# Kernel optimization log

Hardware: AMD Instinct MI355X
Metric: run time of the kernel (lower is better)

## Reference

```python
import jax
import jax.numpy as jnp
from jax import lax

D_MODEL = 1024
BATCH = 4
SEQ = 8192
DEPTH = 2

N_GROUPS = 4
GROUP_WIDTH = D_MODEL // N_GROUPS
D_MIX = N_GROUPS * GROUP_WIDTH
HEAD_DIM = 64
CHUNK = 64
EPS = 1e-6
MASK_VALUE = -1e30
MIN_POS = 1e-30

HA = GROUP_WIDTH // HEAD_DIM
DK_A = HEAD_DIM
DV_A = HEAD_DIM
HB = GROUP_WIDTH // HEAD_DIM
DK_B = HEAD_DIM // 2
DV_B = HEAD_DIM
GLA_GATE_RANK = 16
GLA_GATE_NORMALIZER = 16.0
HC = GROUP_WIDTH // HEAD_DIM
MLA_Q_RANK = 256
MLA_KV_RANK = 128
MLA_NOPE = 64
MLA_ROPE = 32
MLA_V = HEAD_DIM
ROPE_THETA = 10000.0
Q_BLOCK = 128
HD = GROUP_WIDTH // HEAD_DIM
DK_D = HEAD_DIM
DV_D = HEAD_DIM
GDN_CONV = 4
D_FF = 2816
FFN_CONV = 3

IN_SPLITS = (
    HA * DK_A, HA * DK_A, HA * DV_A, HA * DV_A,
    HB * DK_B, HB * DK_B, HB * DV_B, GLA_GATE_RANK, HB * DV_B,
    MLA_Q_RANK, MLA_KV_RANK, MLA_ROPE,
    HD * DK_D, HD * DK_D, HD * DV_D, HD, HD, HD * DV_D,
)
D_IN = sum(IN_SPLITS)


def rms_norm(x, g):
    xf = x.astype(jnp.float32)
    y = xf * lax.rsqrt(jnp.mean(xf * xf, axis=-1, keepdims=True) + EPS)
    return (y * g).astype(x.dtype)


def l2_norm(x):
    xf = x.astype(jnp.float32)
    return xf * lax.rsqrt(jnp.sum(xf * xf, axis=-1, keepdims=True) + EPS)


def heads(t, h, d):
    return t.reshape(t.shape[:-1] + (h, d))


def split_columns(z):
    out = []
    start = 0
    for w in IN_SPLITS:
        out.append(z[..., start:start + w])
        start += w
    return out


def causal_dwconv(x, w):
    k, c = w.shape
    return lax.conv_general_dilated(
        x, w[:, None, :].astype(x.dtype), window_strides=(1,), padding=[(k - 1, 0)],
        dimension_numbers=('NWC', 'WIO', 'NWC'), feature_group_count=c)


def rope_tables(s):
    inv = ROPE_THETA ** (-jnp.arange(0, MLA_ROPE, 2, dtype=jnp.float32) / MLA_ROPE)
    ang = jnp.arange(s, dtype=jnp.float32)[:, None] * inv[None, :]
    return jnp.cos(ang), jnp.sin(ang)


def apply_rope(x, cos, sin):
    xf = x.astype(jnp.float32)
    x1, x2 = xf[..., :MLA_ROPE // 2], xf[..., MLA_ROPE // 2:]
    return jnp.concatenate([x1 * cos - x2 * sin, x2 * cos + x1 * sin], axis=-1).astype(x.dtype)


def chunk_gla(q, k, v, log_f):
    bsz, s, h, dk = q.shape
    dv = v.shape[-1]
    n = s // CHUNK

    def to_chunks(t):
        return t.astype(jnp.float32).reshape(bsz, n, CHUNK, h, t.shape[-1]).transpose(1, 0, 3, 2, 4)

    qc, kc, vc, gc = to_chunks(q), to_chunks(k), to_chunks(v), to_chunks(log_f)
    bc = jnp.cumsum(gc, axis=3)
    causal = jnp.tril(jnp.ones((CHUNK, CHUNK), bool))[:, :, None]

    def step(state, inp):
        q_, k_, v_, b_ = inp
        diff = b_[:, :, :, None, :] - b_[:, :, None, :, :]
        decay = jnp.where(causal, jnp.exp(jnp.where(causal, diff, 0.0)), 0.0)
        attn = jnp.einsum('bhid,bhjd,bhijd->bhij', q_, k_, decay)
        b_last = b_[:, :, -1, :]
        o = (jnp.einsum('bhij,bhjv->bhiv', attn, v_)
             + jnp.einsum('bhid,bhdv->bhiv', q_ * jnp.exp(b_), state))
        state = (jnp.exp(b_last)[..., None] * state
                 + jnp.einsum('bhjd,bhjv->bhdv', k_ * jnp.exp(b_last[:, :, None, :] - b_), v_))
        return state, o

    s0 = jnp.zeros((bsz, h, dk, dv), jnp.float32)
    _, o = lax.scan(step, s0, (qc, kc, vc, bc))
    return o.transpose(1, 0, 3, 2, 4).reshape(bsz, s, h, dv)


def chunk_gated_delta(q, k, v, beta, log_g):
    bsz, s, h, dk = q.shape
    dv = v.shape[-1]
    n = s // CHUNK

    def to_chunks(t):
        t = t.astype(jnp.float32).reshape((bsz, n, CHUNK, h) + t.shape[3:])
        return jnp.moveaxis(t, (1, 3), (0, 2))

    qc, kc, vc = to_chunks(q), to_chunks(k), to_chunks(v)
    bt, gc = to_chunks(beta), to_chunks(log_g)
    b = jnp.cumsum(gc, axis=-1)
    incl = jnp.tril(jnp.ones((CHUNK, CHUNK), bool))
    strict = jnp.tril(jnp.ones((CHUNK, CHUNK), bool), -1)
    diff = b[..., :, None] - b[..., None, :]
    lmask = jnp.where(incl, jnp.exp(jnp.where(incl, diff, 0.0)), 0.0)
    kb = kc * bt[..., None]
    m = jnp.where(strict, jnp.einsum('nbhid,nbhjd->nbhij', kb, kc) * lmask, 0.0)
    eye = jnp.eye(CHUNK, dtype=jnp.float32)
    rhs = jnp.concatenate([vc * bt[..., None], kb * jnp.exp(b)[..., None]], axis=-1)
    sol = lax.linalg.triangular_solve(m + eye, rhs, left_side=True, lower=True, unit_diagonal=True)
    u, w = sol[..., :dv], sol[..., dv:]
    a_qk = jnp.einsum('nbhid,nbhjd->nbhij', qc, kc) * lmask

    def step(state, inp):
        q_, k_, u_, w_, a_, b_ = inp
        v_new = u_ - jnp.einsum('bhcd,bhdv->bhcv', w_, state)
        o = (jnp.einsum('bhcd,bhdv->bhcv', q_ * jnp.exp(b_)[..., None], state)
             + jnp.einsum('bhij,bhjv->bhiv', a_, v_new))
        b_last = b_[..., -1:]
        state = (jnp.exp(b_last)[..., None] * state
                 + jnp.einsum('bhcd,bhcv->bhdv', k_ * jnp.exp(b_last - b_)[..., None], v_new))
        return state, o

    s0 = jnp.zeros((bsz, h, dk, dv), jnp.float32)
    _, o = lax.scan(step, s0, (qc, kc, u, w, a_qk, b))
    return jnp.moveaxis(o, (0, 2), (1, 3)).reshape(bsz, s, h, dv)


def mla_attention(q_nope, q_rope, k_nope, k_rope, v):
    bsz, s, h, _ = q_nope.shape
    nb = s // Q_BLOCK
    scale = (MLA_NOPE + MLA_ROPE) ** -0.5
    key_pos = jnp.arange(s)

    def blocks(t):
        return jnp.moveaxis(t.reshape((bsz, nb, Q_BLOCK) + t.shape[2:]), 1, 0)

    def attend(args):
        qn, qr, blk = args
        sc = (jnp.einsum('bqhd,bkhd->bhqk', qn, k_nope)
              + jnp.einsum('bqhd,bkd->bhqk', qr, k_rope)).astype(jnp.float32) * scale
        q_pos = blk * Q_BLOCK + jnp.arange(Q_BLOCK)
        mask = key_pos[None, :] <= q_pos[:, None]
        p = jax.nn.softmax(jnp.where(mask, sc, MASK_VALUE), axis=-1)
        return jnp.einsum('bhqk,bkhv->bqhv', p.astype(v.dtype), v)

    o = lax.map(attend, (blocks(q_nope), blocks(q_rope), jnp.arange(nb)))
    return jnp.moveaxis(o, 0, 1).reshape(bsz, s, h, v.shape[-1])


def hgrn_lower_bounds(lb_logits):
    p = jax.nn.softmax(lb_logits.astype(jnp.float32), axis=0)
    return jnp.cumsum(p, axis=0) - p[0]


def hgrn2_mixer(q, f_logit, i, g, lb, norm_g):
    dtype = q.dtype
    zf = f_logit.astype(jnp.float32)
    f = lb + (1.0 - lb) * jax.nn.sigmoid(zf)
    log_f = jnp.log(jnp.maximum(f, MIN_POS))
    k = (1.0 - lb) * jax.nn.sigmoid(-zf)
    qh = heads(jax.nn.silu(q), HA, DK_A) * DK_A ** -0.5
    o = chunk_gla(qh, heads(k, HA, DK_A), heads(i, HA, DV_A), heads(log_f, HA, DK_A))
    o = rms_norm(o, norm_g) * jax.nn.sigmoid(heads(g, HA, DV_A).astype(jnp.float32))
    return o.reshape(o.shape[:2] + (HA * DV_A,)).astype(dtype)


def gla_mixer(q, k, v, gate_code, g, w_gk2, b_gk, norm_g):
    dtype = q.dtype
    log_gk = jax.nn.log_sigmoid((gate_code @ w_gk2 + b_gk).astype(jnp.float32)) / GLA_GATE_NORMALIZER
    o = chunk_gla(heads(q, HB, DK_B) * DK_B ** -0.5, heads(k, HB, DK_B), heads(v, HB, DV_B),
                  heads(log_gk, HB, DK_B))
    o = rms_norm(o, norm_g) * jax.nn.silu(heads(g, HB, DV_B).astype(jnp.float32))
    return o.reshape(o.shape[:2] + (HB * DV_B,)).astype(dtype)


def mla_mixer(c_q, c_kv, k_rope, q_norm_g, w_uq, kv_norm_g, w_ukv, cos, sin):
    dtype = c_q.dtype
    q = heads(rms_norm(c_q, q_norm_g) @ w_uq, HC, MLA_NOPE + MLA_ROPE)
    kv = heads(rms_norm(c_kv, kv_norm_g) @ w_ukv, HC, MLA_NOPE + MLA_V)
    q_nope = q[..., :MLA_NOPE]
    q_rope = apply_rope(q[..., MLA_NOPE:], cos[:, None, :], sin[:, None, :])
    k_nope, v = kv[..., :MLA_NOPE], kv[..., MLA_NOPE:]
    k_rope = apply_rope(k_rope, cos, sin)
    o = mla_attention(q_nope, q_rope, k_nope, k_rope, v)
    return o.reshape(o.shape[:2] + (HC * MLA_V,)).astype(dtype)


def gdn_mixer(q, k, v, beta_logit, a, z, conv_w, a_log, dt_bias, norm_g):
    dtype = q.dtype
    qkv = jax.nn.silu(causal_dwconv(jnp.concatenate([q, k, v], axis=-1), conv_w))
    qd = l2_norm(heads(qkv[..., :HD * DK_D], HD, DK_D)) * DK_D ** -0.5
    kd = l2_norm(heads(qkv[..., HD * DK_D:2 * HD * DK_D], HD, DK_D))
    vd = heads(qkv[..., 2 * HD * DK_D:], HD, DV_D)
    beta = jax.nn.sigmoid(beta_logit.astype(jnp.float32))
    log_g = -jnp.exp(a_log.astype(jnp.float32)) * jax.nn.softplus(a.astype(jnp.float32) + dt_bias)
    o = chunk_gated_delta(qd, kd, vd, beta, log_g)
    o = rms_norm(o, norm_g) * jax.nn.silu(heads(z, HD, DV_D).astype(jnp.float32))
    return o.reshape(o.shape[:2] + (HD * DV_D,)).astype(dtype)


def conv_glu_ffn(h, w_gate, w_up, conv_w, w_down):
    gate = causal_dwconv(h @ w_gate, conv_w)
    return (jax.nn.gelu(gate, approximate=True) * (h @ w_up)) @ w_down


def setup_inputs(seed: int = 0) -> dict:
    key = jax.random.key(seed)
    ks = jax.random.split(key, 26)

    def nrm(k, shape, scale):
        return jax.random.normal(k, shape, jnp.float32) * scale

    def gain(k, shape):
        return 1.0 + 0.1 * jax.random.normal(k, shape, jnp.float32)

    dt = jnp.exp(jax.random.uniform(ks[19], (DEPTH, HD), jnp.float32,
                                    jnp.log(1e-3), jnp.log(1e-1)))
    return {
        'x': jax.random.normal(ks[0], (BATCH, SEQ, D_MODEL), jnp.float32),
        'w_in': nrm(ks[1], (DEPTH, D_MODEL, D_IN), D_MODEL ** -0.5),
        'w_out': nrm(ks[2], (DEPTH, D_MIX, D_MODEL), D_MIX ** -0.5),
        'pre_mix_g': gain(ks[3], (DEPTH, D_MODEL)),
        'post_mix_g': gain(ks[4], (DEPTH, D_MODEL)),
        'pre_ffn_g': gain(ks[5], (DEPTH, D_MODEL)),
        'post_ffn_g': gain(ks[6], (DEPTH, D_MODEL)),
        'hgrn_lb_logits': nrm(ks[7], (DEPTH, HA * DK_A), 1.0),
        'hgrn_norm_g': gain(ks[8], (DEPTH, DV_A)),
        'gla_w_gk2': nrm(ks[9], (DEPTH, GLA_GATE_RANK, HB * DK_B), GLA_GATE_RANK ** -0.5),
        'gla_b_gk': nrm(ks[10], (DEPTH, HB * DK_B), 0.1),
        'gla_norm_g': gain(ks[11], (DEPTH, DV_B)),
        'mla_q_norm_g': gain(ks[12], (DEPTH, MLA_Q_RANK)),
        'mla_w_uq': nrm(ks[13], (DEPTH, MLA_Q_RANK, HC * (MLA_NOPE + MLA_ROPE)), MLA_Q_RANK ** -0.5),
# ... rest of the reference not shown
```

## Files before the change

### kernel.hip

```cpp
#include <hip/hip_runtime.h>
#include <hip/hip_cooperative_groups.h>
#include <cstdio>
#include <cstdint>
namespace cg = cooperative_groups;

#define DI __device__ __forceinline__
typedef unsigned short bf16;
typedef __attribute__((ext_vector_type(8))) short bf16x8;
typedef __attribute__((ext_vector_type(4))) short bf16x4;
typedef __attribute__((ext_vector_type(16))) float f32x16;
typedef __attribute__((ext_vector_type(4))) float f32x4;
typedef __attribute__((ext_vector_type(4))) unsigned u32x4;
typedef __attribute__((ext_vector_type(2))) unsigned u32x2;

constexpr int T_ = 32768, S_ = 8192, D_ = 1024, ZLD = 3328, FF = 2816, DIN = 3256;
constexpr float EPS = 1e-6f;
constexpr int ZA_Q = 0, ZA_F = 256, ZA_I = 512, ZA_G = 768, ZB_Q = 1024, ZB_K = 1152, ZB_V = 1280, ZB_G = 1536, ZC_Q = 1792, ZC_KV = 2048,
              ZD_Q = 2176, ZD_K = 2432, ZD_V = 2688, ZD_Z = 2944, ZC_KR = 3200, ZB_CODE = 3232, ZD_BETA = 3248, ZD_A = 3252;
constexpr size_t WIN_E = (size_t)ZLD * 1024, WOUT_E = 1024 * 1024, WGU_E = (size_t)2 * FF * 1024, WDN_E = (size_t)1024 * FF, WUQ_E = 384 * 256, WUKV_E = 512 * 128;
constexpr size_t WO_IN = 0, WO_OUT = WO_IN + WIN_E, WO_GU = WO_OUT + WOUT_E, WO_DN = WO_GU + WGU_E, WO_UQ = WO_DN + WDN_E, WO_UKV = WO_UQ + WUQ_E, WL_E = WO_UKV + WUKV_E;
constexpr size_t OFF_W = 0;
constexpr size_t OFF_CTL = OFF_W + 2 * WL_E * 2;
constexpr size_t OFF_RS = OFF_CTL + 8192;
constexpr size_t OFF_GA = OFF_RS + (size_t)T_ * 4;
// ... 513 lines not shown
      const size_t ci = ((size_t)(b * 128 + c0 + i) * 4 + h);
      u32x2 w; w.x = pk_bf16(st.x, st.y); w.y = pk_bf16(st.z, st.w);
      *(u32x2*)(UT + (ci * 64 + e) * DK + d4) = w;
      st = gg[i] * st + (f32x4){bflo(u[i].x), bfhi(u[i].x), bflo(u[i].y), bfhi(u[i].y)};
    }
  }
}

template <bool SIG>
DI void norm_gate_store(const float* obuf, bool has_add, u32x4 a0, u32x4 a1, const float* __restrict__ ng, u32x4 g0, u32x4 g1, bf16* __restrict__ mixo, int tid) {
  const int i = tid >> 2, e0 = (tid & 3) * 16;
  float o[16]; float ss = 0.f;
#pragma unroll
  for (int k = 0; k < 16; ++k) o[k] = obuf[i * 68 + e0 + k];
  if (has_add) {
#pragma unroll
    for (int k = 0; k < 4; ++k) { o[2 * k] += bflo(a0[k]); o[2 * k + 1] += bfhi(a0[k]); o[8 + 2 * k] += bflo(a1[k]); o[8 + 2 * k + 1] += bfhi(a1[k]); }
  }
#pragma unroll
  for (int k = 0; k < 16; ++k) ss += o[k] * o[k];
  ss += __shfl_xor(ss, 1); ss += __shfl_xor(ss, 2);
  const float rsv = rsqrtf(ss * (1.f / 64.f) + EPS);
  float gt[16];
#pragma unroll
  for (int k = 0; k < 4; ++k) { gt[2 * k] = bflo(g0[k]); gt[2 * k + 1] = bfhi(g0[k]); gt[8 + 2 * k] = bflo(g1[k]); gt[8 + 2 * k + 1] = bfhi(g1[k]); }
  unsigned w[8];
#pragma unroll
  for (int k = 0; k < 8; ++k) {
    float a = o[2 * k] * rsv * ng[e0 + 2 * k], b = o[2 * k + 1] * rsv * ng[e0 + 2 * k + 1];
    a *= SIG ? sigmoidf_(gt[2 * k]) : siluf_(gt[2 * k]);
    b *= SIG ? sigmoidf_(gt[2 * k + 1]) : siluf_(gt[2 * k + 1]);
    w[k] = pk_bf16(a, b);
  }
  u32x4* op = (u32x4*)(mixo + (size_t)i * 1024 + e0);
  op[0] = (u32x4){w[0], w[1], w[2], w[3]}; op[1] = (u32x4){w[4], w[5], w[6], w[7]};
}

template <int DK, bool ISA>
DI void gla_out_item(const Params& p, int l, int ci, unsigned char* lds, int tid) {
  const bf16* z = (const bf16*)(p.ws + OFF_AR + AR_Z);
  const bf16* ST = (const bf16*)(p.ws + OFF_AR + (ISA ? AR_UTA : AR_UTB));
  bf16* mix = (bf16*)(p.ws + OFF_AR + AR_MIX);
  const int h = ci & 3, t0 = (ci >> 2) * 64;
  constexpr int LDK = (DK + 8) * 2;
  float* bcl = (float*)lds;
  float* obuf = (float*)lds;
  unsigned char* qh = lds + 17408;
  unsigned char* kt = qh + 9216;
  unsigned char* qc = kt + 9216;
  unsigned char* vT = qc + 9216;
  unsigned char* stl = vT + 9216;
  unsigned char* attn = stl + 9216;
  const u32x4* gpre = (const u32x4*)(z + (size_t)(t0 + (tid >> 2)) * ZLD + (ISA ? ZA_G : ZB_G) + h * 64 + (tid & 3) * 16);
  const u32x4 gq0 = gpre[0], gq1 = gpre[1];
  bf16 vpre[16];
  {
    const int e = tid & 63, p4 = tid >> 6;
    const int vcol = (ISA ? ZA_I : ZB_V) + h * 64 + e;
#pragma unroll
    for (int jj = 0; jj < 16; ++jj) vpre[jj] = z[(size_t)(t0 + p4 * 16 + jj) * ZLD + vcol];
  }
  constexpr int NPq = 256 / DK, TPPq = 64 / NPq;
  bf16 qpre[TPPq], kpre[TPPq];
  {
    const int d = tid % DK, part = tid / DK;
#pragma unroll
    for (int jj = 0; jj < TPPq; ++jj) {
      const size_t t = (size_t)(t0 + part * TPPq + jj);
      qpre[jj] = z[t * ZLD + (ISA ? ZA_Q + h * 64 : ZB_Q + h * 32) + d];
      kpre[jj] = ISA ? (bf16)0 : z[t * ZLD + ZB_K + h * 32 + d];
    }
  }
  constexpr int CPR0 = DK / 8, NST = (64 * CPR0) / 256;
  u32x4 stpre[NST];
#pragma unroll
  for (int k = 0; k < NST; ++k) { const int id = tid + 256 * k; stpre[k] = *(const u32x4*)(ST + ((size_t)ci * 64 + id / CPR0) * DK + (id % CPR0) * 8); }
  {
    const float* bcg = (const float*)((const unsigned char*)p.out + BC_OFF + (ISA ? 0 : BC_B_OFF)) + (size_t)ci * 64 * DK;
#pragma unroll
    for (int k = 0; k < (64 * DK) / 1024; ++k) *(f32x4*)(bcl + (tid + 256 * k) * 4) = *(const f32x4*)(bcg + (tid + 256 * k) * 4);
    __syncthreads();
  }
  constexpr int NP = 256 / DK, TPP = 64 / NP;
  {
    const int d = tid % DK, part = tid / DK;
    const float lbv = gla_lb<DK, ISA>(p, l, h, d);
    const float bref = bcl[31 * DK + d];
#pragma unroll
    for (int jj = 0; jj < TPP; ++jj) {
      const int j = part * TPP + jj;
      const float kv = ISA ? gla_kval<DK, ISA>(z, t0 + j, h, d, lbv) : bf2f(kpre[jj]);
      const float qv = ISA ? siluf_(bf2f(qpre[jj])) * 0.125f : bf2f(qpre[jj]) * 0.17677669529663687f;
      const float bc = bcl[j * DK + d];
      const float dq = fminf(fmaxf(bc - bref, -80.f), 80.f);
      ((bf16*)qh)[j * (DK + 8) + d] = f2bf(qv * __expf(dq));
      ((bf16*)kt)[j * (DK + 8) + d] = f2bf(kv * __expf(-dq));
      ((bf16*)qc)[j * (DK + 8) + d] = f2bf(qv * __expf(bc));
    }
    const int e = tid & 63, p4 = tid >> 6;
#pragma unroll
    for (int jj = 0; jj < 16; ++jj) { const int j = p4 * 16 + jj; ((bf16*)vT)[e * 72 + j] = vpre[jj]; }
#pragma unroll
    for (int k = 0; k < NST; ++k) { const int id = tid + 256 * k; *(u32x4*)(stl + (id / CPR0) * LDK + (id % CPR0) * 16) = stpre[k]; }
  }
  __syncthreads();
  const int lane = tid & 63, wv = tid >> 6, wm = wv & 1, wn = wv >> 1, r = lane & 31, hh = lane >> 5;
  {
    f32x16 acc = mm32(qh + wm * 32 * LDK, LDK, kt + wn * 32 * LDK, LDK, DK / 16, zero16(), r, hh);
    const int jc = wn * 32 + r;
#pragma unroll
    for (int g = 0; g < 4; ++g)
#pragma unroll
      for (int k = 0; k < 4; ++k) {
        const int i = wm * 32 + 8 * g + 4 * hh + k;
        const float v = (jc <= i) ? acc[4 * g + k] : 0.f;
        ((bf16*)attn)[i * 72 + jc] = f2bf(v);
      }
  }
  __syncthreads();
  {
    f32x16 acc = mm32(attn + wm * 32 * 144, 144, vT + wn * 32 * 144, 144, 4, zero16(), r, hh);
    acc = mm32(qc + wm * 32 * LDK, LDK, stl + wn * 32 * LDK, LDK, DK / 16, acc, r, hh);
    const int e = wn * 32 + r;
#pragma unroll
    for (int g = 0; g < 4; ++g)
#pragma unroll
      for (int k = 0; k < 4; ++k) obuf[(wm * 32 + 8 * g + 4 * hh + k) * 68 + e] = acc[4 * g + k];
  }
  __syncthreads();
  norm_gate_store<ISA>(obuf, false, gq0, gq0, (ISA ? p.hgrn_ng : p.gla_ng) + l * 64, gq0, gq1, mix + (size_t)t0 * 1024 + (ISA ? 0 : 256) + h * 64, tid);
  __syncthreads();
}

DI void gdn_local_item(const Params& p, int l, int ci, unsigned char* lds, int tid) {
  const bf16* z = (const bf16*)(p.ws + OFF_AR + AR_Z);
  float* Ac = (float*)(p.ws + OFF_AR + AR_ACD) + (size_t)ci * 4096;
  bf16* BT = (bf16*)(p.ws + OFF_AR + AR_BTD) + (size_t)ci * 4096;
  bf16* Qeff = (bf16*)(p.ws + OFF_AR + AR_QEFF) + (size_t)ci * 4096;
  bf16* Oloc = (bf16*)(p.ws + OFF_AR + AR_OLOC) + (size_t)ci * 4096;
  const int h = ci & 3, t0 = (ci >> 2) * 64, s0 = t0 & (S_ - 1);
  float* Mf = (float*)lds;
  bf16* WT = (bf16*)lds;
  bf16* UT = (bf16*)(lds + 9216);
  float* X = (float*)(lds + 16384);
  bf16* qn = (bf16*)(lds + 16384);
  bf16* kn = qn + 64 * 72;
  bf16* vb = kn + 64 * 72;
  bf16* kbm = (bf16*)(lds + 49152);
  bf16* aqk = kbm;
  bf16* KtT = kbm + 64 * 72;
  float* sm = (float*)(lds + 49152 + 2 * 9216);
  float* betas = sm; float* bcum = sm + 64;
  const int lane = tid & 63, wv = tid >> 6;
  if (wv == 0) {
    const int t = t0 + lane;
    const float be = sigmoidf_(bf2f(z[(size_t)t * ZLD + ZD_BETA + h]));
    float lg = -__expf(p.gdn_alog[l * 4 + h]) * softplusf_(bf2f(z[(size_t)t * ZLD + ZD_A + h]) + p.gdn_dtb[l * 4 + h]);
#pragma unroll
    for (int o = 1; o < 64; o <<= 1) { const float n = __shfl_up(lg, o); if (lane >= o) lg += n; }
    betas[lane] = be; bcum[lane] = lg;
  }
  __syncthreads();
  {
    const int d = lane, j0 = wv * 16;
    const float* cw = p.gdn_conv + (size_t)l * 4 * 768;
    float qv[16], kv[16];
#pragma unroll
    for (int which = 0; which < 3; ++which) {
      const int cc = which * 256 + h * 64 + d;
      const int zc = (which == 0 ? ZD_Q : (which == 1 ? ZD_K : ZD_V)) + h * 64 + d;
      const float c0 = cw[cc], c1 = cw[768 + cc], c2 = cw[2 * 768 + cc], c3 = cw[3 * 768 + cc];
      float x0 = 0.f, x1 = 0.f, x2 = 0.f;
      if (s0 + j0 >= 3) { x0 = bf2f(z[(size_t)(t0 + j0 - 3) * ZLD + zc]); x1 = bf2f(z[(size_t)(t0 + j0 - 2) * ZLD + zc]); x2 = bf2f(z[(size_t)(t0 + j0 - 1) * ZLD + zc]); }
#pragma unroll
      for (int jj = 0; jj < 16; ++jj) {
        const float x3 = bf2f(z[(size_t)(t0 + j0 + jj) * ZLD + zc]);
        const float o = siluf_(c0 * x0 + c1 * x1 + c2 * x2 + c3 * x3);
        x0 = x1; x1 = x2; x2 = x3;
        if (which == 0) qv[jj] = o; else if (which == 1) kv[jj] = o; else vb[(j0 + jj) * 72 + d] = f2bf(o);
      }
    }
    const float bl = bcum[63];
#pragma unroll
    for (int jj = 0; jj < 16; ++jj) {
      const int j = j0 + jj;
      const float rq = rsqrtf(wave_sum(qv[jj] * qv[jj]) + EPS) * 0.125f;
      const float rk = rsqrtf(wave_sum(kv[jj] * kv[jj]) + EPS);
      const float qq = qv[jj] * rq, kk = kv[jj] * rk;
      qn[j * 72 + d] = f2bf(qq); kn[j * 72 + d] = f2bf(kk); kbm[j * 72 + d] = f2bf(kk * betas[j]);
      Qeff[j * 64 + d] = f2bf(qq * __expf(bcum[j]));
      KtT[d * 72 + j] = f2bf(kk * __expf(bl - bcum[j]));
    }
  }
  __syncthreads();
  const int wm = wv & 1, wn = wv >> 1, r = lane & 31, hh = lane >> 5;
  {
    f32x16 acc = mm32((const unsigned char*)(kbm + wm * 32 * 72), 144, (const unsigned char*)(kn + wn * 32 * 72), 144, 4, zero16(), r, hh);
    f32x16 acc2 = mm32((const unsigned char*)(qn + wm * 32 * 72), 144, (const unsigned char*)(kn + wn * 32 * 72), 144, 4, zero16(), r, hh);
    const int jc = wn * 32 + r; const float bj = bcum[jc];
    __syncthreads();
#pragma unroll
    for (int g = 0; g < 4; ++g)
#pragma unroll
      for (int k = 0; k < 4; ++k) {
        const int i = wm * 32 + 8 * g + 4 * hh + k;
        const float dec = (jc <= i) ? __expf(bcum[i] - bj) : 0.f;
        Mf[i * 64 + jc] = (jc < i) ? acc[4 * g + k] * dec : 0.f;
        aqk[i * 72 + jc] = f2bf(acc2[4 * g + k] * dec);
      }
  }
  __syncthreads();
  {
    const int c = tid & 127, j0 = (tid >> 7) * 32;
    const bf16* srcp = (c < 64) ? vb : kn;
    float xr[32];
#pragma unroll
    for (int j = 0; j < 32; ++j) { const float f = (c < 64) ? betas[j0 + j] : betas[j0 + j] * __expf(bcum[j0 + j]); xr[j] = bf2f(srcp[(j0 + j) * 72 + (c & 63)]) * f; }
    __syncthreads();
#pragma unroll
    for (int j = 0; j < 32; ++j) X[(j0 + j) * 128 + c] = xr[j];
  }
  __syncthreads();
  {
    const int g4 = lane >> 4, c16 = lane & 15;
#pragma unroll
    for (int I = 0; I < 4; ++I) {
      if (I > 0) {
        f32x4 acc0 = (f32x4){0.f, 0.f, 0.f, 0.f}, acc1 = acc0;
#pragma unroll
        for (int J = 0; J < I; ++J) {
#pragma unroll
          for (int kk = 0; kk < 4; ++kk) {
            const float av = Mf[(16 * I + c16) * 64 + 16 * J + 4 * kk + g4];
            const float b0 = X[(16 * J + 4 * kk + g4) * 128 + (2 * wv) * 16 + c16];
            const float b1 = X[(16 * J + 4 * kk + g4) * 128 + (2 * wv + 1) * 16 + c16];
            acc0 = __builtin_amdgcn_mfma_f32_16x16x4f32(av, b0, acc0, 0, 0, 0);
            acc1 = __builtin_amdgcn_mfma_f32_16x16x4f32(av, b1, acc1, 0, 0, 0);
          }
        }
#pragma unroll
        for (int r4 = 0; r4 < 4; ++r4) {
          X[(16 * I + 4 * g4 + r4) * 128 + (2 * wv) * 16 + c16] -= acc0[r4];
          X[(16 * I + 4 * g4 + r4) * 128 + (2 * wv + 1) * 16 + c16] -= acc1[r4];
        }
        __syncthreads();
      }
      if (tid < 128) {
        float x[16];
#pragma unroll
        for (int r4 = 0; r4 < 16; ++r4) x[r4] = X[(16 * I + r4) * 128 + tid];
#pragma unroll
        for (int r4 = 1; r4 < 16; ++r4) {
          const float* mr = Mf + (16 * I + r4) * 64 + 16 * I;
          float a0 = x[r4];
#pragma unroll
          for (int qb = 0; qb < (r4 + 3) / 4; ++qb) {
            const f32x4 m4 = *(const f32x4*)(mr + 4 * qb);
#pragma unroll
            for (int qq = 0; qq < 4; ++qq) if (4 * qb + qq < r4) a0 -= m4[qq] * x[4 * qb + qq];
          }
          x[r4] = a0;
        }
#pragma unroll
        for (int r4 = 0; r4 < 16; ++r4) X[(16 * I + r4) * 128 + tid] = x[r4];
      }
      __syncthreads();
    }
  }
  {
    float xr[64];
    const int c = tid & 127;
    if (tid < 128) {
#pragma unroll
      for (int j = 0; j < 64; ++j) xr[j] = X[j * 128 + c];
    }
    __syncthreads();
    if (tid < 128) {
      bf16* dst = (tid < 64 ? UT : WT) + (tid & 63) * 72;
#pragma unroll
      for (int j = 0; j < 64; j += 8) {
        u32x4 w; w.x = pk_bf16(xr[j], xr[j + 1]); w.y = pk_bf16(xr[j + 2], xr[j + 3]); w.z = pk_bf16(xr[j + 4], xr[j + 5]); w.w = pk_bf16(xr[j + 6], xr[j + 7]);
        *(u32x4*)(dst + j) = w;
      }
    }
  }
  __syncthreads();
  {
    const float bl = bcum[63];
    f32x16 a1 = mm32((const unsigned char*)(WT + wm * 32 * 72), 144, (const unsigned char*)(aqk + wn * 32 * 72), 144, 4, zero16(), r, hh);
    f32x16 a2 = mm32((const unsigned char*)(UT + wm * 32 * 72), 144, (const unsigned char*)(aqk + wn * 32 * 72), 144, 4, zero16(), r, hh);
    f32x16 a3 = mm32((const unsigned char*)(WT + wm * 32 * 72), 144, (const unsigned char*)(KtT + wn * 32 * 72), 144, 4, zero16(), r, hh);
    f32x16 a4 = mm32((const unsigned char*)(KtT + wm * 32 * 72), 144, (const unsigned char*)(UT + wn * 32 * 72), 144, 4, zero16(), r, hh);
    const int cidx = wn * 32 + r;
    const float ebl = __expf(bl);
#pragma unroll
    for (int g = 0; g < 4; ++g) {
      const int rb = wm * 32 + 8 * g + 4 * hh;
      const u32x2 qraw = *(const u32x2*)(Qeff + cidx * 64 + rb);
      u32x2 w;
      w.x = pk_bf16(bflo(qraw.x) - a1[4 * g], bfhi(qraw.x) - a1[4 * g + 1]);
      w.y = pk_bf16(bflo(qraw.y) - a1[4 * g + 2], bfhi(qraw.y) - a1[4 * g + 3]);
      *(u32x2*)(Qeff + cidx * 64 + rb) = w;
      w.x = pk_bf16(a2[4 * g], a2[4 * g + 1]); w.y = pk_bf16(a2[4 * g + 2], a2[4 * g + 3]);
      *(u32x2*)(Oloc + cidx * 64 + rb) = w;
      f32x4 av;
#pragma unroll
      for (int k = 0; k < 4; ++k) av[k] = ((rb + k) == cidx ? ebl : 0.f) - a3[4 * g + k];
      *(f32x4*)(Ac + cidx * 64 + rb) = av;
      w.x = pk_bf16(a4[4 * g], a4[4 * g + 1]); w.y = pk_bf16(a4[4 * g + 2], a4[4 * g + 3]);
      *(u32x2*)(BT + cidx * 64 + rb) = w;
    }
  }
  __syncthreads();
}

DI void gdn_scan_item(const Params& p, int b, int h, int es, unsigned char* lds, int tid) {
  const float* AcB = (const float*)(p.ws + OFF_AR + AR_ACD);
  bf16* BTB = (bf16*)(p.ws + OFF_AR + AR_BTD);
  const int lane = tid & 63, w = tid >> 6, g = lane >> 4, c16 = lane & 15;
  float* stl = (float*)lds;
  for (int i = tid; i < 2 * 16 * 68; i += 256) stl[i] = 0.f;
  __syncthreads();
  f32x4 cur = (f32x4){0.f, 0.f, 0.f, 0.f};
  f32x4 bq[4][4]; bf16 bt[4][4];
  const size_t ci0 = ((size_t)(b * 128) * 4 + h);
  const float* apb = AcB + ci0 * 4096 + (16 * w + c16) * 64 + 16 * g;
  bf16* btb = BTB + ci0 * 4096 + (es * 16 + 4 * g) * 64 + 16 * w + c16;
#pragma unroll
  for (int s4 = 0; s4 < 4; ++s4) {
#pragma unroll
    for (int k = 0; k < 4; ++k) bq[s4][k] = *(const f32x4*)(apb + (size_t)s4 * 4 * 4096 + 4 * k);
#pragma unroll
    for (int k = 0; k < 4; ++k) bt[s4][k] = btb[(size_t)s4 * 4 * 4096 + k * 64];
  }
  for (int c0 = 0; c0 < 128; c0 += 4) {
    const bool pf = (c0 + 4 < 128);
#pragma unroll
    for (int s4 = 0; s4 < 4; ++s4) {
      const int c = c0 + s4;
      const size_t co = (size_t)c * 4 * 4096;
#pragma unroll
      for (int k = 0; k < 4; ++k) btb[co + k * 64] = f2bf(cur[k]);
      const float* sc = stl + (s4 & 1) * 16 * 68;
      f32x4 aq[4];
#pragma unroll
      for (int k = 0; k < 4; ++k) aq[k] = *(const f32x4*)(sc + c16 * 68 + 16 * g + 4 * k);
      f32x4 acc[4];
      acc[0] = (f32x4){bf2f(bt[s4][0]), bf2f(bt[s4][1]), bf2f(bt[s4][2]), bf2f(bt[s4][3])};
      acc[1] = (f32x4){0.f, 0.f, 0.f, 0.f}; acc[2] = acc[1]; acc[3] = acc[1];
#pragma unroll
      for (int q = 0; q < 4; ++q)
#pragma unroll
        for (int k = 0; k < 4; ++k) acc[k] = __builtin_amdgcn_mfma_f32_16x16x4f32(aq[k][q], bq[s4][k][q], acc[k], 0, 0, 0);
      cur = (acc[0] + acc[1]) + (acc[2] + acc[3]);
      if (pf) {
#pragma unroll
        for (int k = 0; k < 4; ++k) bq[s4][k] = *(const f32x4*)(apb + co + (size_t)4 * 4 * 4096 + 4 * k);
#pragma unroll
        for (int k = 0; k < 4; ++k) bt[s4][k] = btb[co + (size_t)4 * 4 * 4096 + k * 64];
      }
      float* sn = stl + ((s4 + 1) & 1) * 16 * 68;
#pragma unroll
      for (int k = 0; k < 4; ++k) sn[(4 * g + k) * 68 + 16 * w + c16] = cur[k];
      __syncthreads();
    }
  }
}

DI void gdn_out_item(const Params& p, int l, int ci, unsigned char* lds, int tid) {
  const bf16* z = (const bf16*)(p.ws + OFF_AR + AR_Z);
  const bf16* ST = (const bf16*)(p.ws + OFF_AR + AR_BTD) + (size_t)ci * 4096;
  const bf16* Qeff = (const bf16*)(p.ws + OFF_AR + AR_QEFF) + (size_t)ci * 4096;
  const bf16* Oloc = (const bf16*)(p.ws + OFF_AR + AR_OLOC) + (size_t)ci * 4096;
  bf16* mix = (bf16*)(p.ws + OFF_AR + AR_MIX);
  const int h = ci & 3, t0 = (ci >> 2) * 64;
  float* obuf = (float*)lds;
  unsigned char* ql = lds + 17408;
  unsigned char* sl = ql + 9216;
  const u32x4* gpre = (const u32x4*)(z + (size_t)(t0 + (tid >> 2)) * ZLD + ZD_Z + h * 64 + (tid & 3) * 16);
  const u32x4 gq0 = gpre[0], gq1 = gpre[1];
  const u32x4* apre = (const u32x4*)(Oloc + (tid >> 2) * 64 + (tid & 3) * 16);
  const u32x4 aq0 = apre[0], aq1 = apre[1];
#pragma unroll
  for (int id = tid; id < 512; id += 256) {
    const int rr = id >> 3, ch = id & 7;
    *(u32x4*)(ql + rr * 144 + ch * 16) = *(const u32x4*)(Qeff + rr * 64 + ch * 8);
    *(u32x4*)(sl + rr * 144 + ch * 16) = *(const u32x4*)(ST + rr * 64 + ch * 8);
  }
  __syncthreads();
  const int lane = tid & 63, wv = tid >> 6, wm = wv & 1, wn = wv >> 1, r = lane & 31, hh = lane >> 5;
  {
    f32x16 acc = mm32(ql + wm * 32 * 144, 144, sl + wn * 32 * 144, 144, 4, zero16(), r, hh);
    const int e = wn * 32 + r;
#pragma unroll
    for (int g = 0; g < 4; ++g)
#pragma unroll
      for (int k = 0; k < 4; ++k) obuf[(wm * 32 + 8 * g + 4 * hh + k) * 68 + e] = acc[4 * g + k];
  }
  __syncthreads();
  norm_gate_store<false>(obuf, true, aq0, aq1, p.gdn_ng + l * 64, gq0, gq1, mix + (size_t)t0 * 1024 + 768 + h * 64, tid);
  __syncthreads();
}

DI void mla_proj_item(const Params& p, int l, int tile, unsigned char* lds, int tid) {
  const bf16* z = (const bf16*)(p.ws + OFF_AR + AR_Z);
  const bf16* Wl = (const bf16*)(p.ws + OFF_W) + (size_t)l * WL_E;
  const bf16* Wuq = Wl + WO_UQ;
  const bf16* Wukv = Wl + WO_UKV;
  bf16* Qg = (bf16*)(p.ws + OFF_AR + AR_Q);
  bf16* Kg = (bf16*)(p.ws + OFF_AR + AR_K);
  bf16* Vt = (bf16*)(p.ws + OFF_AR + AR_VT);
  const int t0 = tile * 64, b = t0 / S_, s0 = t0 % S_;
  unsigned char* Aq = lds;
  unsigned char* Akv = lds + 33792;
  float* rsq = (float*)(lds + 33792 + 17408);
  float* rskv = rsq + 64;
#pragma unroll
  for (int id = tid; id < 64 * 32; id += 256) { const int rr = id >> 5, ch = id & 31; *(u32x4*)(Aq + rr * 528 + ch * 16) = *(const u32x4*)(z + (size_t)(t0 + rr) * ZLD + ZC_Q + ch * 8); }
#pragma unroll
  for (int id = tid; id < 64 * 16; id += 256) { const int rr = id >> 4, ch = id & 15; *(u32x4*)(Akv + rr * 272 + ch * 16) = *(const u32x4*)(z + (size_t)(t0 + rr) * ZLD + ZC_KV + ch * 8); }
  __syncthreads();
  {
    const int rr = tid >> 2, qd = tid & 3;
    float s1 = 0.f, s2 = 0.f;
#pragma unroll
    for (int k = 0; k < 8; ++k) { const u32x4 u = *(const u32x4*)(Aq + rr * 528 + qd * 128 + k * 16);
#pragma unroll
      for (int i = 0; i < 4; ++i) { const float a = bflo(u[i]), b = bfhi(u[i]); s1 += a * a + b * b; } }
#pragma unroll
    for (int k = 0; k < 4; ++k) { const u32x4 u = *(const u32x4*)(Akv + rr * 272 + qd * 64 + k * 16);
#pragma unroll
      for (int i = 0; i < 4; ++i) { const float a = bflo(u[i]), b = bfhi(u[i]); s2 += a * a + b * b; } }
    s1 += __shfl_xor(s1, 1); s1 += __shfl_xor(s1, 2); s2 += __shfl_xor(s2, 1); s2 += __shfl_xor(s2, 2);
    if (qd == 0) { rsq[rr] = rsqrtf(s1 * (1.f / 256.f) + EPS); rskv[rr] = rsqrtf(s2 * (1.f / 128.f) + EPS); }
#pragma unroll
    for (int id = tid; id < 1024; id += 256) {
      const int m = id >> 4, i = id & 15;
      const float inv = __builtin_amdgcn_exp2f(-(float)i * (13.287712379549449f / 16.f));
      const float ang = (float)(s0 + m) * inv;
      const double rev = (double)ang * 0.15915494309189535;
      const float fr = (float)(rev - floor(rev));
      const float sn = __builtin_amdgcn_sinf(fr), cs = __builtin_amdgcn_cosf(fr);
      const float x1 = bf2f(z[(size_t)(t0 + m) * ZLD + ZC_KR + i]), x2 = bf2f(z[(size_t)(t0 + m) * ZLD + ZC_KR + 16 + i]);
      const bf16 o1 = f2bf(x1 * cs - x2 * sn), o2 = f2bf(x2 * cs + x1 * sn);
#pragma unroll
      for (int hd = 0; hd < 4; ++hd) { bf16* kp = Kg + ((size_t)(b * 4 + hd) * S_ + s0 + m) * 96; kp[64 + i] = o1; kp[80 + i] = o2; }
    }
  }
  __syncthreads();
  const int lane = tid & 63, hd = tid >> 6, r = lane & 31, hh = lane >> 5;
  const float QS = 0.10206207261596575f * 1.4426950408889634f;
  {
    f32x16 acc[3][2];
#pragma unroll
    for (int i = 0; i < 3; ++i) { acc[i][0] = zero16(); acc[i][1] = zero16(); }
#pragma unroll 4
    for (int kk = 0; kk < 16; ++kk) {
      bf16x8 af[2], bw[3];
#pragma unroll
      for (int mi = 0; mi < 2; ++mi) af[mi] = *(const bf16x8*)(Aq + (mi * 32 + r) * 528 + kk * 32 + hh * 16);
#pragma unroll
      for (int ni = 0; ni < 3; ++ni) bw[ni] = *(const bf16x8*)(Wuq + ((size_t)(((hd * 16 + kk) * 3 + ni) * 64 + lane)) * 8);
#pragma unroll
      for (int ni = 0; ni < 3; ++ni)
#pragma unroll
        for (int mi = 0; mi < 2; ++mi) acc[ni][mi] = MFMA32(bw[ni], af[mi], acc[ni][mi]);
    }
#pragma unroll
    for (int mi = 0; mi < 2; ++mi) {
      const int m = mi * 32 + r;
      const float sc = rsq[m] * QS;
      bf16* qp = Qg + ((size_t)(b * 4 + hd) * S_ + s0 + m) * 96;
#pragma unroll
      for (int ni = 0; ni < 2; ++ni)
#pragma unroll
        for (int g = 0; g < 4; ++g) {
          u32x2 w; w.x = pk_bf16(acc[ni][mi][4 * g] * sc, acc[ni][mi][4 * g + 1] * sc); w.y = pk_bf16(acc[ni][mi][4 * g + 2] * sc, acc[ni][mi][4 * g + 3] * sc);
          *(u32x2*)(qp + ni * 32 + 8 * g + 4 * hh) = w;
        }
#pragma unroll
      for (int g = 0; g < 2; ++g) {
        float o1[4], o2[4];
#pragma unroll
        for (int k = 0; k < 4; ++k) {
          const int i = 8 * g + 4 * hh + k;
          const float inv = __builtin_amdgcn_exp2f(-(float)i * (13.287712379549449f / 16.f));
          const float ang = (float)(s0 + m) * inv;
          const double rev = (double)ang * 0.15915494309189535;
          const float fr = (float)(rev - floor(rev));
          const float sn = __builtin_amdgcn_sinf(fr), cs = __builtin_amdgcn_cosf(fr);
          const float x1 = acc[2][mi][4 * g + k] * sc, x2 = acc[2][mi][4 * (g + 2) + k] * sc;
          o1[k] = x1 * cs - x2 * sn; o2[k] = x2 * cs + x1 * sn;
        }
        u32x2 w; w.x = pk_bf16(o1[0], o1[1]); w.y = pk_bf16(o1[2], o1[3]);
        *(u32x2*)(qp + 64 + 8 * g + 4 * hh) = w;
        w.x = pk_bf16(o2[0], o2[1]); w.y = pk_bf16(o2[2], o2[3]);
        *(u32x2*)(qp + 80 + 8 * g + 4 * hh) = w;
      }
    }
  }
  {
    f32x16 acc[2][2];
#pragma unroll
    for (int i = 0; i < 2; ++i) { acc[i][0] = zero16(); acc[i][1] = zero16(); }
#pragma unroll
    for (int kk = 0; kk < 8; ++kk) {
      bf16x8 af[2], bw[2];
#pragma unroll
      for (int mi = 0; mi < 2; ++mi) af[mi] = *(const bf16x8*)(Akv + (mi * 32 + r) * 272 + kk * 32 + hh * 16);
#pragma unroll
      for (int ni = 0; ni < 2; ++ni) bw[ni] = *(const bf16x8*)(Wukv + ((size_t)((((hd * 2 + 0) * 8 + kk) * 2 + ni) * 64 + lane)) * 8);
#pragma unroll
      for (int ni = 0; ni < 2; ++ni)
#pragma unroll
        for (int mi = 0; mi < 2; ++mi) acc[ni][mi] = MFMA32(bw[ni], af[mi], acc[ni][mi]);
    }
#pragma unroll
    for (int mi = 0; mi < 2; ++mi) {
      const int m = mi * 32 + r;
      const float sc = rskv[m];
      bf16* kp = Kg + ((size_t)(b * 4 + hd) * S_ + s0 + m) * 96;
#pragma unroll
      for (int ni = 0; ni < 2; ++ni)
#pragma unroll
        for (int g = 0; g < 4; ++g) {
          u32x2 w; w.x = pk_bf16(acc[ni][mi][4 * g] * sc, acc[ni][mi][4 * g + 1] * sc); w.y = pk_bf16(acc[ni][mi][4 * g + 2] * sc, acc[ni][mi][4 * g + 3] * sc);
          *(u32x2*)(kp + ni * 32 + 8 * g + 4 * hh) = w;
        }
    }
  }
  {
    f32x16 acc[2][2];
#pragma unroll
    for (int i = 0; i < 2; ++i) { acc[i][0] = zero16(); acc[i][1] = zero16(); }
#pragma unroll
    for (int kk = 0; kk < 8; ++kk) {
      bf16x8 af[2], bw[2];
#pragma unroll
      for (int mi = 0; mi < 2; ++mi) af[mi] = *(const bf16x8*)(Akv + (mi * 32 + r) * 272 + kk * 32 + hh * 16);
#pragma unroll
      for (int ni = 0; ni < 2; ++ni) bw[ni] = *(const bf16x8*)(Wukv + ((size_t)((((hd * 2 + 1) * 8 + kk) * 2 + ni) * 64 + lane)) * 8);
#pragma unroll
      for (int mi = 0; mi < 2; ++mi)
#pragma unroll
        for (int ni = 0; ni < 2; ++ni) acc[mi][ni] = MFMA32(af[mi], bw[ni], acc[mi][ni]);
    }
#pragma unroll
    for (int ni = 0; ni < 2; ++ni) {
      bf16* vp = Vt + ((size_t)(b * 4 + hd) * 64 + ni * 32 + r) * S_ + s0;
#pragma unroll
      for (int mi = 0; mi < 2; ++mi)
#pragma unroll
        for (int g = 0; g < 4; ++g) {
          const int m = mi * 32 + 8 * g + 4 * hh;
          u32x2 w; w.x = pk_bf16(acc[mi][ni][4 * g] * rskv[m], acc[mi][ni][4 * g + 1] * rskv[m + 1]); w.y = pk_bf16(acc[mi][ni][4 * g + 2] * rskv[m + 2], acc[mi][ni][4 * g + 3] * rskv[m + 3]);
          *(u32x2*)(vp + m) = w;
        }
    }
  }
  __syncthreads();
}

DI void attn_item(const Params& p, int bh, int qb, unsigned char* lds, int tid) {
  const bf16* Qg = (const bf16*)(p.ws + OFF_AR + AR_Q) + (size_t)bh * S_ * 96;
  const bf16* Kg = (const bf16*)(p.ws + OFF_AR + AR_K) + (size_t)bh * S_ * 96;
  const bf16* Vt = (const bf16*)(p.ws + OFF_AR + AR_VT) + (size_t)bh * 64 * S_;
  bf16* mix = (bf16*)(p.ws + OFF_AR + AR_MIX);
  const int lane = tid & 63, w = tid >> 6, r = lane & 31, hh = lane >> 5;
  const int q0 = qb * 128, qrow = q0 + 32 * w + r;
  const int ntiles = 2 * qb + 2;
  constexpr int STG = 64 * 208 + 64 * 144;
  bf16x8 qf[6];
#pragma unroll
  for (int kk = 0; kk < 6; ++kk) qf[kk] = *(const bf16x8*)(Qg + (size_t)qrow * 96 + kk * 16 + hh * 8);
  f32x16 ot[2] = {zero16(), zero16()};
  float mrun = -1e30f, lrun = 0.f;
  u32x4 rk[3], rv[2];
  int krow[3], kch[3];
#pragma unroll
  for (int i = 0; i < 3; ++i) { const int id = tid + 256 * i; krow[i] = id / 12; kch[i] = id % 12; }
  const int vrow0 = tid >> 3, vch = tid & 7;
#pragma unroll
  for (int i = 0; i < 3; ++i) rk[i] = *(const u32x4*)(Kg + (size_t)krow[i] * 96 + kch[i] * 8);
#pragma unroll
  for (int i = 0; i < 2; ++i) rv[i] = *(const u32x4*)(Vt + (size_t)(vrow0 + 32 * i) * S_ + vch * 8);
  __syncthreads();
#pragma unroll
  for (int i = 0; i < 3; ++i) *(u32x4*)(lds + krow[i] * 208 + kch[i] * 16) = rk[i];
#pragma unroll
  for (int i = 0; i < 2; ++i) *(u32x4*)(lds + 13312 + (vrow0 + 32 * i) * 144 + vch * 16) = rv[i];
  __syncthreads();
  for (int kt = 0; kt < ntiles; ++kt) {
    const unsigned char* Ks = lds + (kt & 1) * STG;
    const unsigned char* Vs = Ks + 13312;
    if (kt + 1 < ntiles) {
#pragma unroll
      for (int i = 0; i < 3; ++i) rk[i] = *(const u32x4*)(Kg + (size_t)((kt + 1) * 64 + krow[i]) * 96 + kch[i] * 8);
#pragma unroll
      for (int i = 0; i < 2; ++i) rv[i] = *(const u32x4*)(Vt + (size_t)(vrow0 + 32 * i) * S_ + (kt + 1) * 64 + vch * 8);
    }
    if (kt * 64 <= q0 + 32 * w + 31) {
      f32x16 st[2];
#pragma unroll
      for (int k2 = 0; k2 < 2; ++k2) {
        st[k2] = zero16();
#pragma unroll
        for (int kk = 0; kk < 6; ++kk) {
          bf16x8 kf = *(const bf16x8*)(Ks + (k2 * 32 + r) * 208 + kk * 32 + hh * 16);
          st[k2] = MFMA32(kf, qf[kk], st[k2]);
        }
      }
      if (kt * 64 + 63 > q0 + 32 * w) {
#pragma unroll
        for (int k2 = 0; k2 < 2; ++k2)
#pragma unroll
          for (int g = 0; g < 4; ++g)
#pragma unroll
            for (int k = 0; k < 4; ++k) {
              const int key = kt * 64 + k2 * 32 + 8 * g + 4 * hh + k;
              if (key > qrow) st[k2][4 * g + k] = -1e30f;
            }
      }
      float mt = st[0][0];
#pragma unroll
      for (int k2 = 0; k2 < 2; ++k2)
#pragma unroll
        for (int i = 0; i < 16; ++i) mt = fmaxf(mt, st[k2][i]);
      mt = fmaxf(mt, __shfl_xor(mt, 32));
      const float mnew = fmaxf(mrun, mt);
      const float alpha = __builtin_amdgcn_exp2f(mrun - mnew);
      mrun = mnew;
      float ls = 0.f;
#pragma unroll
      for (int k2 = 0; k2 < 2; ++k2)
#pragma unroll
        for (int i = 0; i < 16; ++i) { const float pv = __builtin_amdgcn_exp2f(st[k2][i] - mnew); st[k2][i] = pv; ls += pv; }
      lrun = lrun * alpha + ls;
      if (__any(alpha != 1.f)) {
#pragma unroll
        for (int dt = 0; dt < 2; ++dt)
#pragma unroll
          for (int i = 0; i < 16; ++i) ot[dt][i] *= alpha;
      }
#pragma unroll
      for (int k2 = 0; k2 < 2; ++k2)
#pragma unroll
        for (int s = 0; s < 2; ++s) {
          u32x4 pw;
          pw.x = pk_bf16(st[k2][8 * s], st[k2][8 * s + 1]); pw.y = pk_bf16(st[k2][8 * s + 2], st[k2][8 * s + 3]);
          pw.z = pk_bf16(st[k2][8 * s + 4], st[k2][8 * s + 5]); pw.w = pk_bf16(st[k2][8 * s + 6], st[k2][8 * s + 7]);
          const bf16x8 pf = __builtin_bit_cast(bf16x8, pw);
#pragma unroll
          for (int dt = 0; dt < 2; ++dt) {
            const unsigned char* vp = Vs + (dt * 32 + r) * 144 + (k2 * 32 + s * 16 + 4 * hh) * 2;
            u32x2 v0 = *(const u32x2*)vp, v1 = *(const u32x2*)(vp + 16);
            u32x4 vw = (u32x4){v0.x, v0.y, v1.x, v1.y};
            ot[dt] = MFMA32(__builtin_bit_cast(bf16x8, vw), pf, ot[dt]);
          }
        }
    }
    if (kt + 1 < ntiles) {
      unsigned char* Kw = lds + ((kt + 1) & 1) * STG;
#pragma unroll
      for (int i = 0; i < 3; ++i) *(u32x4*)(Kw + krow[i] * 208 + kch[i] * 16) = rk[i];
#pragma unroll
      for (int i = 0; i < 2; ++i) *(u32x4*)(Kw + 13312 + (vrow0 + 32 * i) * 144 + vch * 16) = rv[i];
    }
    __syncthreads();
  }
  const float lt = lrun + __shfl_xor(lrun, 32);
  const float inv = 1.f / lt;
  const int b = bh >> 2, hd = bh & 3;
  bf16* op = mix + ((size_t)b * S_ + qrow) * 1024 + 512 + hd * 64;
#pragma unroll
  for (int dt = 0; dt < 2; ++dt)
#pragma unroll
    for (int g = 0; g < 4; ++g) {
      u32x2 wv; wv.x = pk_bf16(ot[dt][4 * g] * inv, ot[dt][4 * g + 1] * inv); wv.y = pk_bf16(ot[dt][4 * g + 2] * inv, ot[dt][4 * g + 3] * inv);
      *(u32x2*)(op + dt * 32 + 8 * g + 4 * hh) = wv;
    }
}
// ... 100 lines not shown
```

Measured before the change: 4.050 ms.

## Stage MLA Q/K writes through LDS for coalesced stores; overlap GDN gate loads

MLA Q and K tiles, including the rotary key part, are now written into per-wave LDS staging buffers and then copied to global memory as full 16-byte row-contiguous stores, replacing scattered 8-byte and 2-byte stores. The rotary key is computed once into LDS and merged into each head's K rows, instead of being written separately to all four heads. In the GDN chunk prep, the beta and decay loads are issued early and their scan moves after the conv so its barrier is shared, and Qeff values are prefetched before the MFMAs. The cost is an extra barrier, more LDS traffic, and a possible LDS aliasing risk at the fixed offsets.

```diff
diff --git a/kernel.hip b/kernel.hip
--- a/kernel.hip
+++ b/kernel.hip
@@ -689,15 +689,7 @@
   float* sm = (float*)(lds + 49152 + 2 * 9216);
   float* betas = sm; float* bcum = sm + 64;
   const int lane = tid & 63, wv = tid >> 6;
-  if (wv == 0) {
-    const int t = t0 + lane;
-    const float be = sigmoidf_(bf2f(z[(size_t)t * ZLD + ZD_BETA + h]));
-    float lg = -__expf(p.gdn_alog[l * 4 + h]) * softplusf_(bf2f(z[(size_t)t * ZLD + ZD_A + h]) + p.gdn_dtb[l * 4 + h]);
-#pragma unroll
-    for (int o = 1; o < 64; o <<= 1) { const float n = __shfl_up(lg, o); if (lane >= o) lg += n; }
-    betas[lane] = be; bcum[lane] = lg;
-  }
-  __syncthreads();
+  const bf16 zbeta_raw = z[(size_t)(t0 + lane) * ZLD + ZD_BETA + h], za_raw = z[(size_t)(t0 + lane) * ZLD + ZD_A + h];
   {
     const int d = lane, j0 = wv * 16;
     const float* cw = p.gdn_conv + (size_t)l * 4 * 768;
@@ -717,6 +709,14 @@
         if (which == 0) qv[jj] = o; else if (which == 1) kv[jj] = o; else vb[(j0 + jj) * 72 + d] = f2bf(o);
       }
     }
+    if (wv == 0) {
+      const float be = sigmoidf_(bf2f(zbeta_raw));
+      float lg = -__expf(p.gdn_alog[l * 4 + h]) * softplusf_(bf2f(za_raw) + p.gdn_dtb[l * 4 + h]);
+#pragma unroll
+      for (int o = 1; o < 64; o <<= 1) { const float n = __shfl_up(lg, o); if (lane >= o) lg += n; }
+      betas[lane] = be; bcum[lane] = lg;
+    }
+    __syncthreads();
     const float bl = bcum[63];
 #pragma unroll
     for (int jj = 0; jj < 16; ++jj) {
@@ -824,6 +824,9 @@
   __syncthreads();
   {
     const float bl = bcum[63];
+    u32x2 qpre[4];
+#pragma unroll
+    for (int g = 0; g < 4; ++g) qpre[g] = *(const u32x2*)(Qeff + (wn * 32 + r) * 64 + wm * 32 + 8 * g + 4 * hh);
     f32x16 a1 = mm32((const unsigned char*)(WT + wm * 32 * 72), 144, (const unsigned char*)(aqk + wn * 32 * 72), 144, 4, zero16(), r, hh);
     f32x16 a2 = mm32((const unsigned char*)(UT + wm * 32 * 72), 144, (const unsigned char*)(aqk + wn * 32 * 72), 144, 4, zero16(), r, hh);
     f32x16 a3 = mm32((const unsigned char*)(WT + wm * 32 * 72), 144, (const unsigned char*)(KtT + wn * 32 * 72), 144, 4, zero16(), r, hh);
@@ -833,7 +836,7 @@
 #pragma unroll
     for (int g = 0; g < 4; ++g) {
       const int rb = wm * 32 + 8 * g + 4 * hh;
-      const u32x2 qraw = *(const u32x2*)(Qeff + cidx * 64 + rb);
+      const u32x2 qraw = qpre[g];
       u32x2 w;
       w.x = pk_bf16(bflo(qraw.x) - a1[4 * g], bfhi(qraw.x) - a1[4 * g + 1]);
       w.y = pk_bf16(bflo(qraw.y) - a1[4 * g + 2], bfhi(qraw.y) - a1[4 * g + 3]);
@@ -980,8 +983,7 @@
       const float sn = __builtin_amdgcn_sinf(fr), cs = __builtin_amdgcn_cosf(fr);
       const float x1 = bf2f(z[(size_t)(t0 + m) * ZLD + ZC_KR + i]), x2 = bf2f(z[(size_t)(t0 + m) * ZLD + ZC_KR + 16 + i]);
       const bf16 o1 = f2bf(x1 * cs - x2 * sn), o2 = f2bf(x2 * cs + x1 * sn);
-#pragma unroll
-      for (int hd = 0; hd < 4; ++hd) { bf16* kp = Kg + ((size_t)(b * 4 + hd) * S_ + s0 + m) * 96; kp[64 + i] = o1; kp[80 + i] = o2; }
+      { bf16* krl = (bf16*)(lds + 51712); krl[m * 32 + i] = o1; krl[m * 32 + 16 + i] = o2; }
     }
   }
   __syncthreads();
@@ -1003,11 +1005,13 @@
 #pragma unroll
         for (int mi = 0; mi < 2; ++mi) acc[ni][mi] = MFMA32(bw[ni], af[mi], acc[ni][mi]);
     }
+    __syncthreads();
+    unsigned char* wbuf = lds + hd * 6400;
 #pragma unroll
     for (int mi = 0; mi < 2; ++mi) {
       const int m = mi * 32 + r;
       const float sc = rsq[m] * QS;
-      bf16* qp = Qg + ((size_t)(b * 4 + hd) * S_ + s0 + m) * 96;
+      bf16* qp = (bf16*)(wbuf + r * 200);
 #pragma unroll
       for (int ni = 0; ni < 2; ++ni)
 #pragma unroll
@@ -1034,6 +1038,12 @@
         w.x = pk_bf16(o2[0], o2[1]); w.y = pk_bf16(o2[2], o2[3]);
         *(u32x2*)(qp + 80 + 8 * g + 4 * hh) = w;
       }
+#pragma unroll
+      for (int k = 0; k < 6; ++k) {
+        const int id = lane + 64 * k, row = id / 12, ch = id % 12;
+        const u32x2 lo = *(const u32x2*)(wbuf + row * 200 + ch * 16), hi = *(const u32x2*)(wbuf + row * 200 + ch * 16 + 8);
+        *(u32x4*)(Qg + ((size_t)(b * 4 + hd) * S_ + s0 + mi * 32 + row) * 96 + ch * 8) = (u32x4){lo.x, lo.y, hi.x, hi.y};
+      }
     }
   }
   {
@@ -1052,11 +1062,13 @@
 #pragma unroll
         for (int mi = 0; mi < 2; ++mi) acc[ni][mi] = MFMA32(bw[ni], af[mi], acc[ni][mi]);
     }
+    unsigned char* wbuf = lds + hd * 6400;
+    const unsigned char* krl = lds + 51712;
 #pragma unroll
     for (int mi = 0; mi < 2; ++mi) {
       const int m = mi * 32 + r;
       const float sc = rskv[m];
-      bf16* kp = Kg + ((size_t)(b * 4 + hd) * S_ + s0 + m) * 96;
+      bf16* kp = (bf16*)(wbuf + r * 200);
 #pragma unroll
       for (int ni = 0; ni < 2; ++ni)
 #pragma unroll
@@ -1064,6 +1076,13 @@
           u32x2 w; w.x = pk_bf16(acc[ni][mi][4 * g] * sc, acc[ni][mi][4 * g + 1] * sc); w.y = pk_bf16(acc[ni][mi][4 * g + 2] * sc, acc[ni][mi][4 * g + 3] * sc);
           *(u32x2*)(kp + ni * 32 + 8 * g + 4 * hh) = w;
         }
+#pragma unroll
+      for (int k = 0; k < 6; ++k) {
+        const int id = lane + 64 * k, row = id / 12, ch = id % 12;
+        const unsigned char* src = (ch < 8) ? (wbuf + row * 200 + ch * 16) : (krl + (mi * 32 + row) * 64 + (ch - 8) * 16);
+        const u32x2 lo = *(const u32x2*)src, hi = *(const u32x2*)(src + 8);
+        *(u32x4*)(Kg + ((size_t)(b * 4 + hd) * S_ + s0 + mi * 32 + row) * 96 + ch * 8) = (u32x4){lo.x, lo.y, hi.x, hi.y};
+      }
     }
   }
   {
```

New measurement: 3.985 ms. About the same (-1.6%).
